# Kernel optimization log

Hardware: AMD Instinct MI355X
Metric: run time of the kernel (lower is better)

The kernel has to match this reference:

```python
"""Bidirectional hybrid encoder trunk: DEPTH post-norm (DeepNorm) layers.

Each layer: one combined input projection of the residual stream x (B,S,D) whose
columns are partitioned among three parallel head groups, which all read the same
(post-normalised) stream:
  A) differential softmax attention, 4 heads (rotary, theta=10000), width 512
  B) FNet Fourier mixing, 4 channel groups of 64: Re(2-D DFT over (positions,
     group channels)) followed by a per-group linear map, width 256
  C) bidirectional gated linear attention (GLA, chunked), 4 heads, width 256;
     one forward and one backward scan with separate low-rank decay gates, summed
Group outputs are concatenated (512+256+256 = D) into ONE output projection, then
x <- LayerNorm(alpha*x + mixer(x)); x <- LayerNorm(alpha*x + SwiGLU(x)).
Input x: (BATCH, SEQ, D_MODEL) float32. Output: (BATCH, SEQ, D_MODEL).
"""
import math
import jax, jax.numpy as jnp
from jax import lax
import numpy as np

D_MODEL = 1024
BATCH = 8
SEQ = 2048
DEPTH = 2

DIFF_HEADS = 4
DIFF_QK_DIM = D_MODEL // 16
DIFF_V_DIM = 2 * DIFF_QK_DIM
DIFF_WIDTH = DIFF_HEADS * DIFF_V_DIM
DIFF_QK_COLS = DIFF_HEADS * 2 * DIFF_QK_DIM
Q_BLOCK = 128
ROPE_THETA = 10000.0
FOURIER_GROUPS = 4
FOURIER_GROUP_DIM = D_MODEL // 16
FOURIER_WIDTH = FOURIER_GROUPS * FOURIER_GROUP_DIM
GLA_HEADS = 4
GLA_V_DIM = D_MODEL // 16
GLA_K_DIM = GLA_V_DIM // 2
GLA_WIDTH = GLA_HEADS * GLA_V_DIM
GLA_K_COLS = GLA_HEADS * GLA_K_DIM
GLA_GATE_RANK = 16
GLA_GATE_TAU = 16.0
GLA_CHUNK = 64
IN_WIDTH = 3 * DIFF_QK_COLS + FOURIER_WIDTH + 2 * GLA_K_COLS + 2 * GLA_WIDTH + 2 * GLA_GATE_RANK
MIX_WIDTH = DIFF_WIDTH + FOURIER_WIDTH + GLA_WIDTH
FFN_HIDDEN = ((math.ceil(8 * D_MODEL / 3) + 255) // 256) * 256
DEEPNORM_ALPHA = (2 * DEPTH) ** 0.25
DEEPNORM_BETA = (8 * DEPTH) ** -0.25
LN_EPS = 1e-5


def layer_norm(x, g, b):
    xf = x.astype(jnp.float32)
    mu = jnp.mean(xf, axis=-1, keepdims=True)
    var = jnp.mean(jnp.square(xf - mu), axis=-1, keepdims=True)
    y = (xf - mu) * lax.rsqrt(var + LN_EPS)
    return (y * g.astype(jnp.float32) + b.astype(jnp.float32)).astype(x.dtype)


def rms_norm(x, g):
    xf = x.astype(jnp.float32)
    y = xf * lax.rsqrt(jnp.mean(jnp.square(xf), axis=-1, keepdims=True) + LN_EPS)
    return (y * g.astype(jnp.float32)).astype(x.dtype)


def rope_tables(seq_len, dim):
    pos = jnp.arange(seq_len, dtype=jnp.float32)
    inv_freq = ROPE_THETA ** (-jnp.arange(0, dim, 2, dtype=jnp.float32) / dim)
    ang = pos[:, None] * inv_freq[None, :]
    return jnp.cos(ang), jnp.sin(ang)


def apply_rope(t, cos, sin):
    tf = t.astype(jnp.float32)
    half = tf.shape[-1] // 2
    t1, t2 = tf[..., :half], tf[..., half:]
    c = cos[None, :, None, None, :]
    s = sin[None, :, None, None, :]
    return jnp.concatenate([t1 * c - t2 * s, t2 * c + t1 * s], axis=-1).astype(t.dtype)


def split_in_proj(h):
    sizes = (DIFF_QK_COLS, DIFF_QK_COLS, DIFF_WIDTH, FOURIER_WIDTH,
             GLA_K_COLS, GLA_K_COLS, GLA_WIDTH, GLA_WIDTH, 2 * GLA_GATE_RANK)
    idx = np.cumsum(sizes)[:-1].tolist()
    return jnp.split(h, idx, axis=-1)


def diff_attention(q, k, v, lam_params, lam_init, g, cos, sin):
    B, S, _ = q.shape
    qh = apply_rope(q.reshape(B, S, DIFF_HEADS, 2, DIFF_QK_DIM), cos, sin)
    kh = apply_rope(k.reshape(B, S, DIFF_HEADS, 2, DIFF_QK_DIM), cos, sin)
    vh = v.reshape(B, S, DIFF_HEADS, DIFF_V_DIM)
    lp = lam_params.astype(jnp.float32)
    lam = jnp.exp(jnp.sum(lp[0] * lp[1])) - jnp.exp(jnp.sum(lp[2] * lp[3])) + lam_init
    scale = DIFF_QK_DIM ** -0.5
    nb = S // Q_BLOCK
    qb = jnp.moveaxis(qh.reshape(B, nb, Q_BLOCK, DIFF_HEADS, 2, DIFF_QK_DIM), 1, 0)

    def block(qi):
        s = jnp.einsum('bqhmd,bkhmd->bhmqk', qi, kh,
                       preferred_element_type=jnp.float32) * scale
        p = jax.nn.softmax(s, axis=-1)
        a = p[:, :, 0] - lam * p[:, :, 1]
        return jnp.einsum('bhqk,bkhe->bqhe', a.astype(vh.dtype), vh)

    o = lax.map(block, qb)
    o = jnp.moveaxis(o, 0, 1).reshape(B, S, DIFF_HEADS, DIFF_V_DIM)
    o = rms_norm(o, g) * (1.0 - lam_init)
    return o.reshape(B, S, DIFF_WIDTH)


def fourier_mix(u, w):
    B, S, _ = u.shape
    uf = u.astype(jnp.float32).reshape(B, S, FOURIER_GROUPS, FOURIER_GROUP_DIM)
    z = jnp.fft.fft2(uf, axes=(1, 3), norm='ortho').real
    y = jnp.einsum('bsgc,gce->bsge', z.astype(u.dtype), w)
    return y.reshape(B, S, FOURIER_WIDTH)


def gla_causal_chunked(q, k, v, g):
    B, H, S, dk = q.shape
    dv = v.shape[-1]
    C = GLA_CHUNK
    N = S // C
    q = q.reshape(B, H, N, C, dk)
    k = k.reshape(B, H, N, C, dk)
    v = v.reshape(B, H, N, C, dv)
    b = lax.cumsum(g.reshape(B, H, N, C, dk), axis=3)
    q_t = q * jnp.exp(b)
    k_t = k * jnp.exp(-b)
    mask = jnp.tril(jnp.ones((C, C), jnp.float32))
    a = jnp.einsum('bhncd,bhned->bhnce', q_t, k_t) * mask
    o_intra = jnp.einsum('bhnce,bhnev->bhncv', a, v)
    b_last = b[:, :, :, -1:, :]
    chunk_kv = jnp.einsum('bhncd,bhncv->bhndv', k * jnp.exp(b_last - b), v)
    chunk_decay = jnp.exp(b_last[:, :, :, 0, :])

    def step(state, inp):
        dec, kv = inp
        return dec[..., None] * state + kv, state

    init = jnp.zeros((B, H, dk, dv), jnp.float32)
    _, s_prev = lax.scan(step, init, (jnp.moveaxis(chunk_decay, 2, 0),
                                      jnp.moveaxis(chunk_kv, 2, 0)))
    s_prev = jnp.moveaxis(s_prev, 0, 2)
    o_inter = jnp.einsum('bhncd,bhndv->bhncv', q_t, s_prev)
    return (o_intra + o_inter).reshape(B, H, S, dv)


def gla_bidirectional(q, k, v, r, z, w2, b2, g):
    B, S, _ = q.shape

    def heads(t, d):
        return t.astype(jnp.float32).reshape(B, S, GLA_HEADS, d).transpose(0, 2, 1, 3)

    qh = heads(q, GLA_K_DIM) * GLA_K_DIM ** -0.5
    kh = heads(k, GLA_K_DIM)
    vh = heads(v, GLA_V_DIM)
    zz = z.astype(jnp.float32).reshape(B, S, 2, GLA_GATE_RANK)
    logit = jnp.einsum('bsdr,drk->dbsk', zz, w2.astype(jnp.float32)) \
        + b2.astype(jnp.float32)[:, None, None, :]
    log_a = jax.nn.log_sigmoid(logit) / GLA_GATE_TAU
    ga_f = heads(log_a[0], GLA_K_DIM)
    ga_b = heads(log_a[1], GLA_K_DIM)
    flip = lambda t: jnp.flip(t, axis=2)
    o_f = gla_causal_chunked(qh, kh, vh, ga_f)
    o_b = flip(gla_causal_chunked(flip(qh), flip(kh), flip(vh), flip(ga_b)))
    o = (o_f + o_b).transpose(0, 2, 1, 3)
    gate = jax.nn.silu(r.astype(jnp.float32)).reshape(B, S, GLA_HEADS, GLA_V_DIM)
    o = rms_norm(o, g) * gate
    return o.reshape(B, S, GLA_WIDTH).astype(q.dtype)


def hybrid_mixer(x, w_in, lam_params, lam_init, diff_g, fourier_w, gla_w2, gla_b2,
                 gla_g, w_out, cos, sin):
    h = jnp.einsum('bsd,de->bse', x, w_in)
    dq, dk, dv, fu, gq, gk, gv, gr, gz = split_in_proj(h)
    o_diff = diff_attention(dq, dk, dv, lam_params, lam_init, diff_g, cos, sin)
    o_four = fourier_mix(fu, fourier_w)
    o_gla = gla_bidirectional(gq, gk, gv, gr, gz, gla_w2, gla_b2, gla_g)
    o = jnp.concatenate([o_diff, o_four.astype(o_diff.dtype), o_gla.astype(o_diff.dtype)], axis=-1)
    return jnp.einsum('bse,ed->bsd', o, w_out)


def swiglu_ffn(x, w_gate, w_up, w_down):
    hg = jnp.einsum('bsd,df->bsf', x, w_gate)
    hu = jnp.einsum('bsd,df->bsf', x, w_up)
    return jnp.einsum('bsf,fd->bsd', jax.nn.silu(hg) * hu, w_down)


def setup_inputs(seed: int = 0) -> dict:
    key = jax.random.key(seed)
    ks = jax.random.split(key, 16)
    f32 = jnp.float32
    nrm = lambda k, shape: jax.random.normal(k, shape, f32)
    x = nrm(ks[0], (BATCH, SEQ, D_MODEL))
    col_scale = jnp.concatenate([
        jnp.ones((2 * DIFF_QK_COLS,), f32),
        jnp.full((DIFF_WIDTH,), DEEPNORM_BETA, f32),
        jnp.ones((FOURIER_WIDTH + 2 * GLA_K_COLS,), f32),
        jnp.full((GLA_WIDTH,), DEEPNORM_BETA, f32),
        jnp.ones((GLA_WIDTH + 2 * GLA_GATE_RANK,), f32)])
    w_in = nrm(ks[1], (DEPTH, D_MODEL, IN_WIDTH)) * (D_MODEL ** -0.5) * col_scale
    diff_lambda = nrm(ks[2], (DEPTH, 4, DIFF_QK_DIM)) * 0.1
    diff_norm_g = 1.0 + 0.02 * nrm(ks[3], (DEPTH, DIFF_V_DIM))
    fourier_w = nrm(ks[4], (DEPTH, FOURIER_GROUPS, FOURIER_GROUP_DIM, FOURIER_GROUP_DIM)) \
        * (FOURIER_GROUP_DIM ** -0.5)
    gla_gate_w2 = nrm(ks[5], (DEPTH, 2, GLA_GATE_RANK, GLA_K_COLS)) * (GLA_GATE_RANK ** -0.5)
    gla_gate_b2 = 0.1 * nrm(ks[6], (DEPTH, 2, GLA_K_COLS))
    gla_norm_g = 1.0 + 0.02 * nrm(ks[7], (DEPTH, GLA_V_DIM))
    w_out = nrm(ks[8], (DEPTH, MIX_WIDTH, D_MODEL)) * (MIX_WIDTH ** -0.5) * DEEPNORM_BETA
    ln1_g = 1.0 + 0.02 * nrm(ks[9], (DEPTH, D_MODEL))
    ln1_b = 0.02 * nrm(ks[10], (DEPTH, D_MODEL))
    ffn_w_gate = nrm(ks[11], (DEPTH, D_MODEL, FFN_HIDDEN)) * (D_MODEL ** -0.5)
    ffn_w_up = nrm(ks[12], (DEPTH, D_MODEL, FFN_HIDDEN)) * (D_MODEL ** -0.5)
    ffn_w_down = nrm(ks[13], (DEPTH, FFN_HIDDEN, D_MODEL)) * (FFN_HIDDEN ** -0.5) * DEEPNORM_BETA
    ln2_g = 1.0 + 0.02 * nrm(ks[14], (DEPTH, D_MODEL))
    ln2_b = 0.02 * nrm(ks[15], (DEPTH, D_MODEL))
    return {"x": x, "w_in": w_in, "diff_lambda": diff_lambda, "diff_norm_g": diff_norm_g,
            "fourier_w": fourier_w, "gla_gate_w2": gla_gate_w2, "gla_gate_b2": gla_gate_b2,
            "gla_norm_g": gla_norm_g, "w_out": w_out, "ln1_g": ln1_g, "ln1_b": ln1_b,
            "ffn_w_gate": ffn_w_gate, "ffn_w_up": ffn_w_up, "ffn_w_down": ffn_w_down,
            "ln2_g": ln2_g, "ln2_b": ln2_b}


def reference(x, w_in, diff_lambda, diff_norm_g, fourier_w, gla_gate_w2, gla_gate_b2,
              gla_norm_g, w_out, ln1_g, ln1_b, ffn_w_gate, ffn_w_up, ffn_w_down,
              ln2_g, ln2_b):
    cos, sin = rope_tables(x.shape[1], DIFF_QK_DIM)
    for l in range(DEPTH):
        lam_init = 0.8 - 0.6 * math.exp(-0.3 * l)
        m = hybrid_mixer(x, w_in[l], diff_lambda[l], lam_init, diff_norm_g[l], fourier_w[l],
                         gla_gate_w2[l], gla_gate_b2[l], gla_norm_g[l], w_out[l], cos, sin)
        x = layer_norm(DEEPNORM_ALPHA * x + m.astype(x.dtype), ln1_g[l], ln1_b[l])
        f = swiglu_ffn(x, ffn_w_gate[l], ffn_w_up[l], ffn_w_down[l])
        x = layer_norm(DEEPNORM_ALPHA * x + f.astype(x.dtype), ln2_g[l], ln2_b[l])
    return x
```

## Files before the change

kernel.hip:

```cpp
#include <hip/hip_runtime.h>
#include <cstdint>
#include <cstdio>
#include <cmath>

typedef unsigned short bf16_t;
namespace cfg {
constexpr int B = 8, S = 2048, D = 1024, T = B * S, L = 2;
constexpr int INW = 2592, NIN = 3072, FF = 2816, NGU = 2 * FF;
constexpr float ALPHA = 1.41421356237309515f;
constexpr float EPS = 1e-5f;
constexpr float QSCALE = 0.125f * 1.4426950408889634f;
constexpr float GQSCALE = 0.17677669529663687f;
constexpr size_t MiB = 1u << 20;
constexpr size_t WS_CTL = 0;
constexpr size_t WS_VEC = 1 * MiB;
constexpr size_t V_ROPEC = WS_VEC, V_ROPES = WS_VEC + 256 * 1024, V_MF = WS_VEC + 512 * 1024;
constexpr size_t V_C1IN = WS_VEC + 768 * 1024, V_C2IN = V_C1IN + 24 * 1024, V_C1GU = V_C2IN + 24 * 1024, V_C2GU = V_C1GU + 44 * 1024;
constexpr size_t WS_WIN = 2 * MiB, WS_WOUT = 14 * MiB, WS_WGU = 18 * MiB, WS_WDN = 40 * MiB, WS_TAB = 51 * MiB;
constexpr size_t SZ_WIN = 6 * MiB, SZ_WOUT = 2 * MiB, SZ_WGU = 11 * MiB, SZ_WDN = 5632 * 1024;
constexpr size_t WS_XB = 67 * MiB;
constexpr size_t WS_Y1 = 99 * MiB, WS_Q = 99 * MiB, WS_K = 115 * MiB, WS_V = 131 * MiB, WS_XT = 147 * MiB;
constexpr size_t WS_ACT = 163 * MiB, WS_GQK = 163 * MiB, WS_GV = 171 * MiB, WS_GR = 179 * MiB, WS_GL = 187 * MiB, WS_OC = 203 * MiB, WS_OF = 235 * MiB;
constexpr size_t WS_ST1 = 251 * MiB, WS_ST2 = 253 * MiB, WS_DEC = 255 * MiB, WS_END = 256 * MiB;
}
// ... 332 lines not shown
    __device__ __forceinline__ void operator()(const f32x4 (&acc)[2][2][4][2], const Unit& u, int wr, int wc, int fr, int fq) const {
        asm volatile("" : "+v"(fr), "+v"(fq));
        const int cw = 32 * wc + 8 * fq;
#pragma unroll
        for (int ai = 0; ai < 2; ++ai)
#pragma unroll
            for (int m = 0; m < 4; ++m) { const int row = u.pm * BM + 128 * ai + 64 * wr + 16 * m + fr; bf16_t* dst = OC + (size_t)(u.pn * 2048 + row) * 1024 + 512 + cw;
                st8(dst, acc[ai][0][m][0], acc[ai][0][m][1]); st8(dst + 128, acc[ai][1][m][0], acc[ai][1][m][1]); }
    }
};
}
namespace att {
using bf16x8 = __attribute__((ext_vector_type(8))) short;
using s16x4  = __attribute__((ext_vector_type(4))) short;
using f32x16 = __attribute__((ext_vector_type(16))) float;
using u32x4  = __attribute__((ext_vector_type(4))) unsigned;
constexpr int NW = 8, QBLK = 32, KVBLK = 64, LD = 512, NT = cfg::S / KVBLK;
constexpr int SHM_V = KVBLK * 128 * 2, SHM_K = KVBLK * 128 * 2, SHM_X = 2 * SHM_V + 2 * SHM_K, SHM_ATTN = SHM_X + NW * 64 * 4;
constexpr float THRL = 6.0f;
#define ATT_KSWZ(row, colB) ((row) * 256 + ((colB) ^ (((row) & 7) << 4)))
#define ATT_SBAR() __builtin_amdgcn_sched_barrier(0)
__device__ __forceinline__ int crow(int r, int hi) { return (r & 3) + 8 * (r >> 2) + 4 * hi; }
__device__ __forceinline__ unsigned cvtpk(float lo, float hi) { unsigned r; asm volatile("v_cvt_pk_bf16_f32 %0, %1, %2" : "=v"(r) : "v"(lo), "v"(hi)); return r; }
__device__ __forceinline__ void partialSM(f32x16& p0, f32x16& p1, float& m_reg, float& alpha) {
  float pmax = p0[0];
#pragma unroll
  for (int r = 1; r < 16; ++r) pmax = fmaxf(pmax, p0[r]);
#pragma unroll
  for (int r = 0; r < 16; ++r) pmax = fmaxf(pmax, p1[r]);
  { auto rr = __builtin_amdgcn_permlane32_swap(__float_as_uint(pmax), __float_as_uint(pmax), false, false); pmax = fmaxf(__uint_as_float(rr[0]), __uint_as_float(rr[1])); }
  float mn;
  if (__builtin_expect(__all(pmax - m_reg <= THRL), 1)) { mn = m_reg; alpha = 1.f; }
  else { mn = fmaxf(m_reg, pmax); alpha = __builtin_amdgcn_exp2f(m_reg - mn); m_reg = mn; }
#pragma unroll
  for (int r = 0; r < 16; ++r) p0[r] = p0[r] - mn;
#pragma unroll
  for (int r = 0; r < 16; ++r) p1[r] = p1[r] - mn;
#pragma unroll
  for (int r = 0; r < 16; ++r) p0[r] = __builtin_amdgcn_exp2f(p0[r]);
}
__device__ __forceinline__ void finishSM(f32x16& p0, f32x16& p1, float alpha, float& l_reg, bf16x8& pa0, bf16x8& pa1, bf16x8& pa2, bf16x8& pa3) {
#pragma unroll
  for (int r = 0; r < 16; ++r) p1[r] = __builtin_amdgcn_exp2f(p1[r]);
  float ps = 0;
#pragma unroll
  for (int r = 0; r < 16; ++r) ps += p0[r];
#pragma unroll
  for (int r = 0; r < 16; ++r) ps += p1[r];
  { auto rr = __builtin_amdgcn_permlane32_swap(__float_as_uint(ps), __float_as_uint(ps), false, false); ps = __uint_as_float(rr[0]) + __uint_as_float(rr[1]); }
  l_reg = l_reg * alpha + ps;
#define ATT_PK4(P, BASE, OUT) do { unsigned a0 = cvtpk(P[BASE + 0], P[BASE + 1]), a1 = cvtpk(P[BASE + 2], P[BASE + 3]);   \
    unsigned b0 = cvtpk(P[BASE + 4], P[BASE + 5]), b1 = cvtpk(P[BASE + 6], P[BASE + 7]);                              \
    auto r0 = __builtin_amdgcn_permlane32_swap(a0, b0, false, false); auto r1 = __builtin_amdgcn_permlane32_swap(a1, b1, false, false); \
    u32x4 w = {r0[0], r1[0], r0[1], r1[1]}; OUT = *reinterpret_cast<bf16x8*>(&w); } while (0)
  ATT_PK4(p0, 0, pa0); ATT_PK4(p0, 8, pa1); ATT_PK4(p1, 0, pa2); ATT_PK4(p1, 8, pa3);
#undef ATT_PK4
}
__device__ __forceinline__ void qkt(f32x16& p0, f32x16& p1, const char* Ks, const bf16x8* qr, int r32, int hi, int mofs) {
  p0 = f32x16{}; p1 = f32x16{};
#pragma unroll
  for (int d0 = 0; d0 < 4; ++d0) { const int cb = (mofs + d0 * 16 + hi * 8) * 2;
    const bf16x8 b0 = *reinterpret_cast<const bf16x8*>(Ks + ATT_KSWZ(r32, cb));
    const bf16x8 b1 = *reinterpret_cast<const bf16x8*>(Ks + ATT_KSWZ(32 + r32, cb));
    p0 = __builtin_amdgcn_mfma_f32_32x32x16_bf16(b0, qr[d0], p0, 0, 0, 0);
    p1 = __builtin_amdgcn_mfma_f32_32x32x16_bf16(b1, qr[d0], p1, 0, 0, 0); }
}
__device__ __forceinline__ int v_st(int k, int c) { const int kk = (k & ~0xC) | ((k & 4) << 1) | ((k & 8) >> 1); return ((kk >> 3) * 4 + (c >> 5)) * 512 + ((kk & 7) * 32 + (c & 31)) * 2; }
__device__ __forceinline__ int v_rd_base(int lane) { return ((lane & 3) << 3) | (((lane >> 2) & 3) << 6) | (((lane >> 4) & 1) << 5) | (((lane >> 5) & 1) << 8); }
constexpr int v_rd_off(int d0, int ks, int half) { return d0 * 512 + ks * 4096 + half * 2048; }
template <int OFF> __device__ __forceinline__ s16x4 tr_read(int vb) { s16x4 r; asm volatile("ds_read_b64_tr_b16 %0, %1 offset:%2" : "=&v"(r) : "v"(vb), "i"(OFF) : "memory"); return r; }
template <int D0> __device__ __forceinline__ void pv_one(f32x16& od, int vb, bf16x8 pa0, bf16x8 pa1, bf16x8 pa2, bf16x8 pa3) {
  const s16x4 l0 = tr_read<v_rd_off(D0, 0, 0)>(vb), h0 = tr_read<v_rd_off(D0, 0, 1)>(vb), l1 = tr_read<v_rd_off(D0, 1, 0)>(vb), h1 = tr_read<v_rd_off(D0, 1, 1)>(vb);
  const s16x4 l2 = tr_read<v_rd_off(D0, 2, 0)>(vb), h2 = tr_read<v_rd_off(D0, 2, 1)>(vb), l3 = tr_read<v_rd_off(D0, 3, 0)>(vb), h3 = tr_read<v_rd_off(D0, 3, 1)>(vb);
  asm volatile("s_waitcnt lgkmcnt(0)" ::: "memory"); ATT_SBAR();
#define ATT_PK(L, H) (bf16x8){L[0], L[1], L[2], L[3], H[0], H[1], H[2], H[3]}
  od = __builtin_amdgcn_mfma_f32_32x32x16_bf16(pa0, ATT_PK(l0, h0), od, 0, 0, 0);
  od = __builtin_amdgcn_mfma_f32_32x32x16_bf16(pa1, ATT_PK(l1, h1), od, 0, 0, 0);
  od = __builtin_amdgcn_mfma_f32_32x32x16_bf16(pa2, ATT_PK(l2, h2), od, 0, 0, 0);
  od = __builtin_amdgcn_mfma_f32_32x32x16_bf16(pa3, ATT_PK(l3, h3), od, 0, 0, 0);
#undef ATT_PK
}
__device__ __forceinline__ void pv_d0(f32x16* o, int vb, bf16x8 pa0, bf16x8 pa1, bf16x8 pa2, bf16x8 pa3) {
  pv_one<0>(o[0], vb, pa0, pa1, pa2, pa3); pv_one<1>(o[1], vb, pa0, pa1, pa2, pa3); pv_one<2>(o[2], vb, pa0, pa1, pa2, pa3); pv_one<3>(o[3], vb, pa0, pa1, pa2, pa3);
}

__device__ __forceinline__ void attn_unit(int b, int h, int qb, const bf16_t* __restrict__ Qg, const bf16_t* __restrict__ Kg, const bf16_t* __restrict__ Vg, bf16_t* __restrict__ OC,
                                          const float* __restrict__ lamp, const float* __restrict__ dgv, int layer, char* lds) {
  int tid_o = threadIdx.x; asm volatile("" : "+v"(tid_o));
  const int tid = tid_o, wid = __builtin_amdgcn_readfirstlane(tid >> 6), lane = tid & 63, r32 = lane & 31, hi = lane >> 5, mp = wid >> 2, wl = wid & 3, mofs = mp * 64;
  char* V_lds = lds; char* K_lds = lds + 2 * SHM_V;
  float* ws = (float*)(lds + SHM_X) + wid * 64; float* li_l = ws; float* al_l = ws + 32;
  float m_reg = -1e30f, l_reg = 0; f32x16 o[4] = {}; bf16x8 qr[4];
  const int q0 = qb * 128 + wl * QBLK;
  const bf16_t* Qw = Qg + (size_t)(b * cfg::S + q0 + r32) * LD + h * 128 + mofs + hi * 8;
#pragma unroll
  for (int d0 = 0; d0 < 4; ++d0) qr[d0] = *reinterpret_cast<const bf16x8*>(Qw + d0 * 16);
  const bf16_t* Kh = Kg + (size_t)b * cfg::S * LD + h * 128; const bf16_t* Vh = Vg + (size_t)b * cfg::S * LD + h * 128;
  const int sr = tid >> 4, sc = (tid & 15) * 8, vst0 = v_st(sr, sc), vst1 = v_st(32 + sr, sc);
  const int vb0 = (int)(uintptr_t)V_lds + v_rd_base(lane);
  struct { bf16x8 vs0, vs1, ks0, ks1; } sr_[2];
#define ATT_SLOAD(i, k0) do { sr_[i].vs0 = *reinterpret_cast<const bf16x8*>(&Vh[(size_t)((k0) + sr) * LD + sc]); sr_[i].vs1 = *reinterpret_cast<const bf16x8*>(&Vh[(size_t)((k0) + 32 + sr) * LD + sc]); \
    sr_[i].ks0 = *reinterpret_cast<const bf16x8*>(&Kh[(size_t)((k0) + sr) * LD + sc]); sr_[i].ks1 = *reinterpret_cast<const bf16x8*>(&Kh[(size_t)((k0) + 32 + sr) * LD + sc]); } while (0)
#define ATT_SWRITE(bf, i) do { *(bf16x8*)(V_lds + (bf) * SHM_V + vst0) = sr_[i].vs0; *(bf16x8*)(V_lds + (bf) * SHM_V + vst1) = sr_[i].vs1; const int kc = sc * 2; \
    *(bf16x8*)(K_lds + (bf) * SHM_K + ATT_KSWZ(sr, kc)) = sr_[i].ks0; *(bf16x8*)(K_lds + (bf) * SHM_K + ATT_KSWZ(32 + sr, kc)) = sr_[i].ks1; } while (0)
#define ATT_SWAIT() asm volatile("s_waitcnt vmcnt(4)" ::: "memory")
#define ATT_RESC(a) do { if (__any((a) < 1.f)) { if (hi == 0) al_l[r32] = (a); asm volatile("s_waitcnt lgkmcnt(0)" ::: "memory"); \
    _Pragma("unroll") for (int d = 0; d < 4; ++d) _Pragma("unroll") for (int r = 0; r < 16; ++r) o[d][r] *= al_l[crow(r, hi)]; } } while (0)
  f32x16 pA0, pA1, pB0, pB1; float alA, alB; bf16x8 pa0, pa1, pa2, pa3;
  ATT_SLOAD(0, 0); asm volatile("s_waitcnt vmcnt(0)" ::: "memory"); ATT_SWRITE(0, 0); __syncthreads();
  qkt(pA0, pA1, K_lds, qr, r32, hi, mofs); partialSM(pA0, pA1, m_reg, alA);
  ATT_SLOAD(1, KVBLK); ATT_SLOAD(0, 2 * KVBLK);
  ATT_SWAIT(); ATT_SWRITE(1, 1); __syncthreads();
  for (int j = 1; j + 1 < NT; j += 2) {
    ATT_SBAR(); qkt(pB0, pB1, K_lds + SHM_K, qr, r32, hi, mofs);
    finishSM(pA0, pA1, alA, l_reg, pa0, pa1, pa2, pa3); ATT_SBAR();
    ATT_SLOAD(1, (j + 2) * KVBLK); ATT_SBAR();
    pv_d0(o, vb0, pa0, pa1, pa2, pa3); partialSM(pB0, pB1, m_reg, alB);
    __syncthreads(); ATT_SWAIT(); ATT_SWRITE(0, 0);
    ATT_RESC(alB); __syncthreads();
    ATT_SBAR(); qkt(pA0, pA1, K_lds, qr, r32, hi, mofs);
    finishSM(pB0, pB1, alB, l_reg, pa0, pa1, pa2, pa3); ATT_SBAR();
    if (j + 3 < NT) ATT_SLOAD(0, (j + 3) * KVBLK); ATT_SBAR();
    pv_d0(o, vb0 + SHM_V, pa0, pa1, pa2, pa3); partialSM(pA0, pA1, m_reg, alA);
    __syncthreads(); ATT_SWAIT(); ATT_SWRITE(1, 1);
    ATT_RESC(alA); __syncthreads();
  }
  ATT_SBAR(); qkt(pB0, pB1, K_lds + SHM_K, qr, r32, hi, mofs);
  finishSM(pA0, pA1, alA, l_reg, pa0, pa1, pa2, pa3); ATT_SBAR();
  pv_d0(o, vb0, pa0, pa1, pa2, pa3); partialSM(pB0, pB1, m_reg, alB);
  __syncthreads(); ATT_RESC(alB);
  finishSM(pB0, pB1, alB, l_reg, pa0, pa1, pa2, pa3); ATT_SBAR();
  pv_d0(o, vb0 + SHM_V, pa0, pa1, pa2, pa3);
  if (hi == 0) li_l[r32] = l_reg; asm volatile("s_waitcnt lgkmcnt(0)" ::: "memory");
  float rli[16];
#pragma unroll
  for (int r = 0; r < 16; ++r) rli[r] = __builtin_amdgcn_rcpf(li_l[crow(r, hi)]);
#pragma unroll
  for (int d0 = 0; d0 < 4; ++d0)
#pragma unroll
    for (int r = 0; r < 16; ++r) o[d0][r] *= rli[r];
  __syncthreads();
  float* X = (float*)lds;
  if (mp == 1) {
#pragma unroll
    for (int r = 0; r < 16; ++r)
#pragma unroll
      for (int d0 = 0; d0 < 4; ++d0) X[(wl * 32 + crow(r, hi)) * 128 + d0 * 32 + r32] = o[d0][r];
  }
  __syncthreads();
  if (mp == 0) {
    int layer_o = __builtin_amdgcn_readfirstlane(layer); asm volatile("" : "+s"(layer_o)); const float lam_init = layer_o == 0 ? 0.2f : 0.35550906759f;
    float lam; { float s1 = lamp[lane] * lamp[64 + lane], s2 = lamp[128 + lane] * lamp[192 + lane];
      s1 = xadd<1>(s1); s2 = xadd<1>(s2); s1 = xadd<2>(s1); s2 = xadd<2>(s2); s1 = xadd<4>(s1); s2 = xadd<4>(s2); s1 = xadd<8>(s1); s2 = xadd<8>(s2); s1 = xadd<16>(s1); s2 = xadd<16>(s2); s1 = xadd<32>(s1); s2 = xadd<32>(s2);
      lam = __expf(s1) - __expf(s2) + lam_init; }
    float gq[4];
#pragma unroll
    for (int d0 = 0; d0 < 4; ++d0) gq[d0] = dgv[d0 * 32 + r32] * (1.f - lam_init);
#pragma unroll
    for (int r = 0; r < 16; ++r) {
      float ssq = 0.f;
#pragma unroll
      for (int d0 = 0; d0 < 4; ++d0) { const float df = o[d0][r] - lam * X[(wl * 32 + crow(r, hi)) * 128 + d0 * 32 + r32]; o[d0][r] = df; ssq += df * df; }
      ssq = xadd<1>(ssq); ssq = xadd<2>(ssq); ssq = xadd<4>(ssq); ssq = xadd<8>(ssq); ssq = xadd<16>(ssq);
      const float rn = rsqrtf(ssq * (1.f / 128.f) + cfg::EPS);
      bf16_t* dst = OC + (size_t)(b * cfg::S + q0 + crow(r, hi)) * 1024 + h * 128 + r32;
#pragma unroll
      for (int d0 = 0; d0 < 4; ++d0) dst[d0 * 32] = (bf16_t)(cvtpk(o[d0][r] * rn * gq[d0], 0.f) & 0xffffu);
    }
  }
  __syncthreads();
#undef ATT_SLOAD
#undef ATT_SWRITE
#undef ATT_SWAIT
#undef ATT_RESC
}
#undef ATT_KSWZ
#undef ATT_SBAR
}
namespace gla {
using att::bf16x8; using att::s16x4; using att::f32x16; using att::u32x4; using att::crow; using att::cvtpk; using att::tr_read;
typedef float f32x4 __attribute__((ext_vector_type(4)));
typedef unsigned u32x2 __attribute__((ext_vector_type(2)));
#define GLAS __attribute__((address_space(3)))
constexpr int KT_STRIDE = 144;
constexpr int A_KT = 0, A_V = 36864, A_BEND = A_V + 32768;
constexpr int B_QT = 0, B_KT = 32768, B_V = 65536, B_SC = 98304;
__device__ __forceinline__ int v_st64(int k, int c) { const int kk = (k & ~0xC) | ((k & 4) << 1) | ((k & 8) >> 1); return ((kk >> 3) * 2 + (c >> 5)) * 512 + ((kk & 7) * 32 + (c & 31)) * 2; }
constexpr int v_off64(int d0, int ks, int half) { return d0 * 512 + ks * 2048 + half * 1024; }
__device__ __forceinline__ float bf2f_(unsigned short v) { return __uint_as_float((unsigned)v << 16); }
__device__ __forceinline__ void load_v_tile(const bf16_t* __restrict__ src, GLAS unsigned char* dst, int lane) {
    u32x4 tv[8];
#pragma unroll
    for (int i = 0; i < 8; ++i) { const int row = (lane >> 3) + 8 * i, ch = lane & 7; tv[i] = *(const u32x4*)(src + (size_t)row * 256 + ch * 8); }
#pragma unroll
    for (int i = 0; i < 8; ++i) { const int row = (lane >> 3) + 8 * i, ch = lane & 7; *(GLAS u32x4*)(dst + v_st64(row, ch * 8)) = tv[i]; }
}
#define GLA_PK(L, H) (bf16x8){L[0], L[1], L[2], L[3], H[0], H[1], H[2], H[3]}
// ... 454 lines not shown
            asm volatile("s_waitcnt vmcnt(0)" ::: "memory");
        } else {
            XB_SPIN(xb_ld(&bar[XB_XGEN(b.x)]) == gen, bar);
            __builtin_amdgcn_fence(__ATOMIC_ACQUIRE, "agent");
            asm volatile("s_waitcnt vmcnt(0)" ::: "memory");
        }
    }
    __syncthreads();
}


#define FILL_RSL(STP) do { pg8::Unit u0_; if (S.next(0, u0_)) { int tq_ = threadIdx.x; asm volatile("" : "+v"(tq_)); const int row_ = u0_.pm * 256 + (tq_ >> 1), hf_ = tq_ & 1; \
    typedef float f32x4_ __attribute__((ext_vector_type(4))); typedef float f32x2_ __attribute__((ext_vector_type(2))); \
    const f32x4_* sp_ = (const f32x4_*)((STP) + (size_t)row_ * 32 + hf_ * 16); const f32x4_ x0 = sp_[0], x1 = sp_[1], x2 = sp_[2], x3 = sp_[3]; \
    float sm_ = ((x0[0] + x0[2]) + (x1[0] + x1[2])) + ((x2[0] + x2[2]) + (x3[0] + x3[2])), sq_ = ((x0[1] + x0[3]) + (x1[1] + x1[3])) + ((x2[1] + x2[3]) + (x3[1] + x3[3])); \
    sm_ = xadd<1>(sm_); sq_ = xadd<1>(sq_); const float mu_ = sm_ * (1.f / 1024.f), rstd_ = rsqrtf(fmaxf(sq_ * (1.f / 1024.f) - mu_ * mu_, 0.f) + EPS); \
    if (hf_ == 0) *(LAS f32x2_*)(ldsl + RSL_OFF + 8 * (tq_ >> 1)) = (f32x2_){rstd_, -rstd_ * mu_}; } \
    __syncthreads(); } while (0)

enum { PH_PRO = 0, PH_IN = 1, PH_ATT = 2, PH_MIXB = 3, PH_OUT = 4, PH_GU = 5, PH_DN = 6, PH_FIN = 13, N_PHASES = 14 };
struct MArgs { const float* in[16]; float* out; unsigned char* ws; int ph_lo, ph_hi, li, pad; };

__global__ void __launch_bounds__(NWAVES * 64, 2) mk_fwd(MArgs a) {
    extern __shared__ __attribute__((aligned(16))) unsigned char lds[];
    LAS unsigned char* ldsl = (LAS unsigned char*)lds;
    volatile LAS unsigned* MISC = (volatile LAS unsigned*)(ldsl + MISC_OFF);
    const int tid = threadIdx.x;
    const int G = gridDim.x, bx = blockIdx.x, vcu = (G % 8 == 0) ? (bx % 8) * (G / 8) + bx / 8 : bx;
    unsigned char* ws = a.ws;
    for (int u = tid; u < (LDS_BYTES - LDSCTL_OFF) / 4; u += NWAVES * 64) ((LAS unsigned*)(ldsl + LDSCTL_OFF))[u] = 0u;
    __syncthreads();
    XcdBarrier bar; bar.bar = (unsigned*)(ws + WS_CTL) + CW_BAR + a.li * XCD_BAR_WORDS; bar.x = 0; bar.st = nullptr;
    if (a.ph_hi - a.ph_lo > 1) bar = xcd_barrier_post((unsigned*)(ws + WS_CTL) + CW_BAR + a.li * XCD_BAR_WORDS, MISC + 8);
    const int G0 = G, bx0 = bx, vcu0 = vcu; unsigned char* const ws0 = ws;
    for (int ph = a.ph_lo; ph < a.ph_hi; ++ph) {
        int G = G0, bx = bx0, vcu = vcu0; unsigned zo = 0u; asm volatile("" : "+s"(G), "+s"(bx), "+s"(vcu), "+s"(zo)); unsigned char* ws = ws0 + zo;
        const int l = (ph >= 1 && ph <= 12) ? (ph - 1) / 6 : 0;
        const int kind = (ph == 0) ? PH_PRO : (ph == PH_FIN ? PH_FIN : 1 + (ph - 1) % 6);
        if (kind == PH_PRO) {
            { pro::Inputs pin{a.in[0], a.in[1], a.in[4], a.in[5], a.in[8], a.in[9], a.in[10], a.in[11], a.in[12], a.in[13], a.in[14], a.in[15]}; pro::prologue(ws, pin, ldsl + RING_OFF, vcu, G); }
        } else if (kind == PH_IN) {
            pg8::Gemm g{(const bf16_t*)(ws + WS_XB), (const bf16_t*)(ws + WS_WIN + l * SZ_WIN), T, NIN, D}; pg8::StaticOrder S; S.init(T, NIN, G, bx);
            if (l) FILL_RSL((const float*)(ws + WS_ST2));
            pg8::FEpiIn E{ws, a.in[6] + l * 256, l, (const LAS float*)(ldsl + RSL_OFF)};
            pg8::gemm_phase<pg8::FEpiIn, pg8::StaticOrder, true, true>(ldsl + RING_OFF, g, S, E);
        } else if (kind == PH_ATT) {
            for (int i = 0; i < 2; ++i) { const int idx = vcu * 2 + i; if (idx >= 512) break; const int bh = idx >> 4, qb = idx & 15;
// ... 73 lines not shown
```

Before: 1.260 ms.

## Restructure diff-attention loop: MFMA row-sum, split K/V staging, balanced epilogue

Rewrites the differential-attention inner loop. Row sums of P are now computed by an extra MFMA against a ones vector instead of VALU reductions, and the softmax tracks a running max offset so the subtraction is skipped in the common case. K/V loads from global memory are split between the two wave groups, and K/V LDS reads are software-pipelined with explicit lgkmcnt waits interleaved with the MFMAs. The epilogue now splits the differential combine and RMS norm evenly across both wave groups, staging the output through LDS so stores are coalesced. In exchange it adds more barriers, more register pressure, and more intricate synchronisation that must stay correct.

```diff
diff --git a/kernel.hip b/kernel.hip
--- a/kernel.hip
+++ b/kernel.hip
@@ -378,33 +378,23 @@
 #define ATT_SBAR() __builtin_amdgcn_sched_barrier(0)
 __device__ __forceinline__ int crow(int r, int hi) { return (r & 3) + 8 * (r >> 2) + 4 * hi; }
 __device__ __forceinline__ unsigned cvtpk(float lo, float hi) { unsigned r; asm volatile("v_cvt_pk_bf16_f32 %0, %1, %2" : "=v"(r) : "v"(lo), "v"(hi)); return r; }
-__device__ __forceinline__ void partialSM(f32x16& p0, f32x16& p1, float& m_reg, float& alpha) {
-  float pmax = p0[0];
-#pragma unroll
-  for (int r = 1; r < 16; ++r) pmax = fmaxf(pmax, p0[r]);
-#pragma unroll
-  for (int r = 0; r < 16; ++r) pmax = fmaxf(pmax, p1[r]);
+__device__ __forceinline__ void softmaxP(f32x16& p0, f32x16& p1, float& m_reg, f32x16& negm, float& alpha, bool first, bf16x8& pa0, bf16x8& pa1, bf16x8& pa2, bf16x8& pa3) {
+#define ATT_M3(a, b, c) fmaxf(fmaxf(a, b), c)
+  const float t0 = ATT_M3(p0[0], p0[1], p0[2]), t1 = ATT_M3(p0[3], p0[4], p0[5]), t2 = ATT_M3(p0[6], p0[7], p0[8]), t3 = ATT_M3(p0[9], p0[10], p0[11]), t4 = ATT_M3(p0[12], p0[13], p0[14]);
+  const float t5 = ATT_M3(p0[15], p1[0], p1[1]), t6 = ATT_M3(p1[2], p1[3], p1[4]), t7 = ATT_M3(p1[5], p1[6], p1[7]), t8 = ATT_M3(p1[8], p1[9], p1[10]), t9 = ATT_M3(p1[11], p1[12], p1[13]);
+  const float u0 = ATT_M3(t0, t1, t2), u1 = ATT_M3(t3, t4, t5), u2 = ATT_M3(t6, t7, t8), u3 = ATT_M3(t9, p1[14], p1[15]);
+  float pmax = fmaxf(fmaxf(u0, u1), fmaxf(u2, u3));
+#undef ATT_M3
   { auto rr = __builtin_amdgcn_permlane32_swap(__float_as_uint(pmax), __float_as_uint(pmax), false, false); pmax = fmaxf(__uint_as_float(rr[0]), __uint_as_float(rr[1])); }
-  float mn;
-  if (__builtin_expect(__all(pmax - m_reg <= THRL), 1)) { mn = m_reg; alpha = 1.f; }
-  else { mn = fmaxf(m_reg, pmax); alpha = __builtin_amdgcn_exp2f(m_reg - mn); m_reg = mn; }
-#pragma unroll
-  for (int r = 0; r < 16; ++r) p0[r] = p0[r] - mn;
-#pragma unroll
-  for (int r = 0; r < 16; ++r) p1[r] = p1[r] - mn;
+  const float thr = first ? -3.0e38f : THRL;
+  if (__builtin_expect(__all(pmax <= thr), 1)) { alpha = 1.f; }
+  else { const float dl = first ? pmax : fmaxf(pmax, 0.f); alpha = first ? 0.f : __builtin_amdgcn_exp2f(-dl); m_reg += dl;
+#pragma unroll
+    for (int r = 0; r < 16; ++r) { p0[r] -= dl; p1[r] -= dl; negm[r] = -m_reg; } }
 #pragma unroll
   for (int r = 0; r < 16; ++r) p0[r] = __builtin_amdgcn_exp2f(p0[r]);
-}
-__device__ __forceinline__ void finishSM(f32x16& p0, f32x16& p1, float alpha, float& l_reg, bf16x8& pa0, bf16x8& pa1, bf16x8& pa2, bf16x8& pa3) {
 #pragma unroll
   for (int r = 0; r < 16; ++r) p1[r] = __builtin_amdgcn_exp2f(p1[r]);
-  float ps = 0;
-#pragma unroll
-  for (int r = 0; r < 16; ++r) ps += p0[r];
-#pragma unroll
-  for (int r = 0; r < 16; ++r) ps += p1[r];
-  { auto rr = __builtin_amdgcn_permlane32_swap(__float_as_uint(ps), __float_as_uint(ps), false, false); ps = __uint_as_float(rr[0]) + __uint_as_float(rr[1]); }
-  l_reg = l_reg * alpha + ps;
 #define ATT_PK4(P, BASE, OUT) do { unsigned a0 = cvtpk(P[BASE + 0], P[BASE + 1]), a1 = cvtpk(P[BASE + 2], P[BASE + 3]);   \
     unsigned b0 = cvtpk(P[BASE + 4], P[BASE + 5]), b1 = cvtpk(P[BASE + 6], P[BASE + 7]);                              \
     auto r0 = __builtin_amdgcn_permlane32_swap(a0, b0, false, false); auto r1 = __builtin_amdgcn_permlane32_swap(a1, b1, false, false); \
@@ -412,123 +402,146 @@
   ATT_PK4(p0, 0, pa0); ATT_PK4(p0, 8, pa1); ATT_PK4(p1, 0, pa2); ATT_PK4(p1, 8, pa3);
 #undef ATT_PK4
 }
-__device__ __forceinline__ void qkt(f32x16& p0, f32x16& p1, const char* Ks, const bf16x8* qr, int r32, int hi, int mofs) {
-  p0 = f32x16{}; p1 = f32x16{};
-#pragma unroll
-  for (int d0 = 0; d0 < 4; ++d0) { const int cb = (mofs + d0 * 16 + hi * 8) * 2;
-    const bf16x8 b0 = *reinterpret_cast<const bf16x8*>(Ks + ATT_KSWZ(r32, cb));
-    const bf16x8 b1 = *reinterpret_cast<const bf16x8*>(Ks + ATT_KSWZ(32 + r32, cb));
-    p0 = __builtin_amdgcn_mfma_f32_32x32x16_bf16(b0, qr[d0], p0, 0, 0, 0);
-    p1 = __builtin_amdgcn_mfma_f32_32x32x16_bf16(b1, qr[d0], p1, 0, 0, 0); }
+template <int OFF> __device__ __forceinline__ bf16x8 k_read(int ka) { bf16x8 r; asm volatile("ds_read_b128 %0, %1 offset:%2" : "=&v"(r) : "v"(ka), "i"(OFF) : "memory"); return r; }
+template <int KB> __device__ __forceinline__ void k_load2(bf16x8* kf, int ka0, int ka1) {
+  kf[0] = k_read<KB * SHM_K>(ka0); kf[1] = k_read<KB * SHM_K + 8192>(ka0); kf[2] = k_read<KB * SHM_K>(ka1); kf[3] = k_read<KB * SHM_K + 8192>(ka1);
+}
+__device__ __forceinline__ void qk_mma2(f32x16& p0, f32x16& p1, const bf16x8* kf, bf16x8 q0, bf16x8 q1) {
+  p0 = __builtin_amdgcn_mfma_f32_32x32x16_bf16(kf[0], q0, p0, 0, 0, 0); p1 = __builtin_amdgcn_mfma_f32_32x32x16_bf16(kf[1], q0, p1, 0, 0, 0);
+  p0 = __builtin_amdgcn_mfma_f32_32x32x16_bf16(kf[2], q1, p0, 0, 0, 0); p1 = __builtin_amdgcn_mfma_f32_32x32x16_bf16(kf[3], q1, p1, 0, 0, 0);
 }
 __device__ __forceinline__ int v_st(int k, int c) { const int kk = (k & ~0xC) | ((k & 4) << 1) | ((k & 8) >> 1); return ((kk >> 3) * 4 + (c >> 5)) * 512 + ((kk & 7) * 32 + (c & 31)) * 2; }
 __device__ __forceinline__ int v_rd_base(int lane) { return ((lane & 3) << 3) | (((lane >> 2) & 3) << 6) | (((lane >> 4) & 1) << 5) | (((lane >> 5) & 1) << 8); }
 constexpr int v_rd_off(int d0, int ks, int half) { return d0 * 512 + ks * 4096 + half * 2048; }
 template <int OFF> __device__ __forceinline__ s16x4 tr_read(int vb) { s16x4 r; asm volatile("ds_read_b64_tr_b16 %0, %1 offset:%2" : "=&v"(r) : "v"(vb), "i"(OFF) : "memory"); return r; }
-template <int D0> __device__ __forceinline__ void pv_one(f32x16& od, int vb, bf16x8 pa0, bf16x8 pa1, bf16x8 pa2, bf16x8 pa3) {
-  const s16x4 l0 = tr_read<v_rd_off(D0, 0, 0)>(vb), h0 = tr_read<v_rd_off(D0, 0, 1)>(vb), l1 = tr_read<v_rd_off(D0, 1, 0)>(vb), h1 = tr_read<v_rd_off(D0, 1, 1)>(vb);
-  const s16x4 l2 = tr_read<v_rd_off(D0, 2, 0)>(vb), h2 = tr_read<v_rd_off(D0, 2, 1)>(vb), l3 = tr_read<v_rd_off(D0, 3, 0)>(vb), h3 = tr_read<v_rd_off(D0, 3, 1)>(vb);
-  asm volatile("s_waitcnt lgkmcnt(0)" ::: "memory"); ATT_SBAR();
+struct VF { s16x4 l[4], h[4]; };
+template <int KS> __device__ __forceinline__ void vf_load(VF& f, int vb) {
+  f.l[0] = tr_read<v_rd_off(0, KS, 0)>(vb); f.h[0] = tr_read<v_rd_off(0, KS, 1)>(vb); f.l[1] = tr_read<v_rd_off(1, KS, 0)>(vb); f.h[1] = tr_read<v_rd_off(1, KS, 1)>(vb);
+  f.l[2] = tr_read<v_rd_off(2, KS, 0)>(vb); f.h[2] = tr_read<v_rd_off(2, KS, 1)>(vb); f.l[3] = tr_read<v_rd_off(3, KS, 0)>(vb); f.h[3] = tr_read<v_rd_off(3, KS, 1)>(vb);
+}
+__device__ __forceinline__ void pv_step(f32x16* o, bf16x8 pa, const VF& f) {
 #define ATT_PK(L, H) (bf16x8){L[0], L[1], L[2], L[3], H[0], H[1], H[2], H[3]}
-  od = __builtin_amdgcn_mfma_f32_32x32x16_bf16(pa0, ATT_PK(l0, h0), od, 0, 0, 0);
-  od = __builtin_amdgcn_mfma_f32_32x32x16_bf16(pa1, ATT_PK(l1, h1), od, 0, 0, 0);
-  od = __builtin_amdgcn_mfma_f32_32x32x16_bf16(pa2, ATT_PK(l2, h2), od, 0, 0, 0);
-  od = __builtin_amdgcn_mfma_f32_32x32x16_bf16(pa3, ATT_PK(l3, h3), od, 0, 0, 0);
+  o[0] = __builtin_amdgcn_mfma_f32_32x32x16_bf16(pa, ATT_PK(f.l[0], f.h[0]), o[0], 0, 0, 0);
+  o[1] = __builtin_amdgcn_mfma_f32_32x32x16_bf16(pa, ATT_PK(f.l[1], f.h[1]), o[1], 0, 0, 0);
+  o[2] = __builtin_amdgcn_mfma_f32_32x32x16_bf16(pa, ATT_PK(f.l[2], f.h[2]), o[2], 0, 0, 0);
+  o[3] = __builtin_amdgcn_mfma_f32_32x32x16_bf16(pa, ATT_PK(f.l[3], f.h[3]), o[3], 0, 0, 0);
 #undef ATT_PK
 }
-__device__ __forceinline__ void pv_d0(f32x16* o, int vb, bf16x8 pa0, bf16x8 pa1, bf16x8 pa2, bf16x8 pa3) {
-  pv_one<0>(o[0], vb, pa0, pa1, pa2, pa3); pv_one<1>(o[1], vb, pa0, pa1, pa2, pa3); pv_one<2>(o[2], vb, pa0, pa1, pa2, pa3); pv_one<3>(o[3], vb, pa0, pa1, pa2, pa3);
-}
-
+#define ATT_LWAIT(n) do { asm volatile("s_waitcnt lgkmcnt(" #n ")" ::: "memory"); ATT_SBAR(); } while (0)
+template <int MP> __device__ __forceinline__ void att_give(const f32x16* o, float* Xw, int r32, int hi) {
+  constexpr int RG = MP ? 0 : 8;
+#pragma unroll
+  for (int rr = 0; rr < 8; ++rr)
+#pragma unroll
+    for (int d0 = 0; d0 < 4; ++d0) Xw[(crow(RG + rr, hi) & 15) * 128 + d0 * 32 + r32] = o[d0][RG + rr];
+}
+template <int MP> __device__ __forceinline__ void att_fin(const f32x16* o, const float* Xr, float lam, const float (&gq)[4], bf16_t* OCw, int r32, int hi, int lane) {
+  constexpr int RK = MP ? 8 : 0;
+  unsigned pk[8][4];
+#pragma unroll
+  for (int rr = 0; rr < 8; ++rr) { const int lr = crow(RK + rr, hi) & 15;
+    float df[4], ssq = 0.f;
+#pragma unroll
+    for (int d0 = 0; d0 < 4; ++d0) { const float x = Xr[lr * 128 + d0 * 32 + r32]; df[d0] = MP ? x - lam * o[d0][RK + rr] : o[d0][RK + rr] - lam * x; ssq += df[d0] * df[d0]; }
+    ssq = xadd<1>(ssq); ssq = xadd<2>(ssq); ssq = xadd<4>(ssq); ssq = xadd<8>(ssq); ssq = xadd<16>(ssq);
+    const float rn = rsqrtf(ssq * (1.f / 128.f) + cfg::EPS);
+#pragma unroll
+    for (int d0 = 0; d0 < 4; ++d0) pk[rr][d0] = cvtpk(df[d0] * rn * gq[d0], 0.f); }
+  char* stg = (char*)Xr;
+#pragma unroll
+  for (int rr = 0; rr < 8; ++rr) { const int lr = crow(RK + rr, hi) & 15;
+#pragma unroll
+    for (int d0 = 0; d0 < 4; ++d0) *(unsigned short*)(stg + lr * 272 + (d0 * 32 + r32) * 2) = (unsigned short)pk[rr][d0]; }
+#pragma unroll
+  for (int i = 0; i < 4; ++i) { const int c = lane + 64 * i, row = c >> 4, cc = c & 15;
+    const u32x4 v = *(const u32x4*)(stg + row * 272 + cc * 16); *(u32x4*)(OCw + (size_t)row * 1024 + cc * 8) = v; }
+}
 __device__ __forceinline__ void attn_unit(int b, int h, int qb, const bf16_t* __restrict__ Qg, const bf16_t* __restrict__ Kg, const bf16_t* __restrict__ Vg, bf16_t* __restrict__ OC,
                                           const float* __restrict__ lamp, const float* __restrict__ dgv, int layer, char* lds) {
   int tid_o = threadIdx.x; asm volatile("" : "+v"(tid_o));
   const int tid = tid_o, wid = __builtin_amdgcn_readfirstlane(tid >> 6), lane = tid & 63, r32 = lane & 31, hi = lane >> 5, mp = wid >> 2, wl = wid & 3, mofs = mp * 64;
   char* V_lds = lds; char* K_lds = lds + 2 * SHM_V;
-  float* ws = (float*)(lds + SHM_X) + wid * 64; float* li_l = ws; float* al_l = ws + 32;
-  float m_reg = -1e30f, l_reg = 0; f32x16 o[4] = {}; bf16x8 qr[4];
+  float* ws = (float*)(lds + SHM_X) + wid * 64; float* al_l = ws + 32;
+  float m_reg = 0.f; f32x16 o[4] = {}, ol = {}, negm = {}; bf16x8 qr[4];
   const int q0 = qb * 128 + wl * QBLK;
   const bf16_t* Qw = Qg + (size_t)(b * cfg::S + q0 + r32) * LD + h * 128 + mofs + hi * 8;
 #pragma unroll
   for (int d0 = 0; d0 < 4; ++d0) qr[d0] = *reinterpret_cast<const bf16x8*>(Qw + d0 * 16);
   const bf16_t* Kh = Kg + (size_t)b * cfg::S * LD + h * 128; const bf16_t* Vh = Vg + (size_t)b * cfg::S * LD + h * 128;
-  const int sr = tid >> 4, sc = (tid & 15) * 8, vst0 = v_st(sr, sc), vst1 = v_st(32 + sr, sc);
   const int vb0 = (int)(uintptr_t)V_lds + v_rd_base(lane);
-  struct { bf16x8 vs0, vs1, ks0, ks1; } sr_[2];
-#define ATT_SLOAD(i, k0) do { sr_[i].vs0 = *reinterpret_cast<const bf16x8*>(&Vh[(size_t)((k0) + sr) * LD + sc]); sr_[i].vs1 = *reinterpret_cast<const bf16x8*>(&Vh[(size_t)((k0) + 32 + sr) * LD + sc]); \
-    sr_[i].ks0 = *reinterpret_cast<const bf16x8*>(&Kh[(size_t)((k0) + sr) * LD + sc]); sr_[i].ks1 = *reinterpret_cast<const bf16x8*>(&Kh[(size_t)((k0) + 32 + sr) * LD + sc]); } while (0)
-#define ATT_SWRITE(bf, i) do { *(bf16x8*)(V_lds + (bf) * SHM_V + vst0) = sr_[i].vs0; *(bf16x8*)(V_lds + (bf) * SHM_V + vst1) = sr_[i].vs1; const int kc = sc * 2; \
-    *(bf16x8*)(K_lds + (bf) * SHM_K + ATT_KSWZ(sr, kc)) = sr_[i].ks0; *(bf16x8*)(K_lds + (bf) * SHM_K + ATT_KSWZ(32 + sr, kc)) = sr_[i].ks1; } while (0)
-#define ATT_SWAIT() asm volatile("s_waitcnt vmcnt(4)" ::: "memory")
+  const int ka0 = (int)(uintptr_t)K_lds + ATT_KSWZ(r32, (mofs + hi * 8) * 2);
+  const bf16x8 ones = {0x3F80, 0x3F80, 0x3F80, 0x3F80, 0x3F80, 0x3F80, 0x3F80, 0x3F80};
+  const int gt = tid & 255, gr = gt >> 4, gc = (gt & 15) * 8;
+  const bf16_t* gsrc = (mp ? Kh : Vh) + (size_t)gr * LD + gc;
+  char* gdst = mp ? K_lds + ATT_KSWZ(gr, gc * 2) : V_lds + v_st(gr, gc);
+  const int tofs = mp ? 2 : 0;
+  bf16x8 st_[2][4];
+#define ATT_GLOAD(i, t) do { const int t_ = (t) < NT ? (t) : NT - 1;     \
+    _Pragma("unroll") for (int q_ = 0; q_ < 4; ++q_) st_[i][q_] = *reinterpret_cast<const bf16x8*>(gsrc + (size_t)(t_ * 64 + 16 * q_) * LD); } while (0)
+#define ATT_GWRITE(i, t) do { asm volatile("s_waitcnt vmcnt(4)" ::: "memory"); if ((t) < NT) { \
+    _Pragma("unroll") for (int q_ = 0; q_ < 4; ++q_) *(bf16x8*)(gdst + (i) * 16384 + q_ * 4096) = st_[i][q_]; } } while (0)
 #define ATT_RESC(a) do { if (__any((a) < 1.f)) { if (hi == 0) al_l[r32] = (a); asm volatile("s_waitcnt lgkmcnt(0)" ::: "memory"); \
-    _Pragma("unroll") for (int d = 0; d < 4; ++d) _Pragma("unroll") for (int r = 0; r < 16; ++r) o[d][r] *= al_l[crow(r, hi)]; } } while (0)
-  f32x16 pA0, pA1, pB0, pB1; float alA, alB; bf16x8 pa0, pa1, pa2, pa3;
-  ATT_SLOAD(0, 0); asm volatile("s_waitcnt vmcnt(0)" ::: "memory"); ATT_SWRITE(0, 0); __syncthreads();
-  qkt(pA0, pA1, K_lds, qr, r32, hi, mofs); partialSM(pA0, pA1, m_reg, alA);
-  ATT_SLOAD(1, KVBLK); ATT_SLOAD(0, 2 * KVBLK);
-  ATT_SWAIT(); ATT_SWRITE(1, 1); __syncthreads();
-  for (int j = 1; j + 1 < NT; j += 2) {
-    ATT_SBAR(); qkt(pB0, pB1, K_lds + SHM_K, qr, r32, hi, mofs);
-    finishSM(pA0, pA1, alA, l_reg, pa0, pa1, pa2, pa3); ATT_SBAR();
-    ATT_SLOAD(1, (j + 2) * KVBLK); ATT_SBAR();
-    pv_d0(o, vb0, pa0, pa1, pa2, pa3); partialSM(pB0, pB1, m_reg, alB);
-    __syncthreads(); ATT_SWAIT(); ATT_SWRITE(0, 0);
-    ATT_RESC(alB); __syncthreads();
-    ATT_SBAR(); qkt(pA0, pA1, K_lds, qr, r32, hi, mofs);
-    finishSM(pB0, pB1, alB, l_reg, pa0, pa1, pa2, pa3); ATT_SBAR();
-    if (j + 3 < NT) ATT_SLOAD(0, (j + 3) * KVBLK); ATT_SBAR();
-    pv_d0(o, vb0 + SHM_V, pa0, pa1, pa2, pa3); partialSM(pA0, pA1, m_reg, alA);
-    __syncthreads(); ATT_SWAIT(); ATT_SWRITE(1, 1);
-    ATT_RESC(alA); __syncthreads();
+    _Pragma("unroll") for (int r = 0; r < 16; ++r) { const float a_ = al_l[crow(r, hi)]; ol[r] *= a_; _Pragma("unroll") for (int d = 0; d < 4; ++d) o[d][r] *= a_; } } } while (0)
+  f32x16 s0, s1; float al; bf16x8 pa0, pa1, pa2, pa3, kf[8]; VF f0, f1;
+#define ATT_VSEG(I, p) do { ATT_GWRITE(I, (p) + tofs); ATT_GLOAD(I, (p) + tofs + 2); ATT_SBAR(); \
+    softmaxP(s0, s1, m_reg, negm, al, (p) == 0, pa0, pa1, pa2, pa3); ATT_RESC(al); } while (0)
+#define ATT_OL(pa) ol = __builtin_amdgcn_mfma_f32_32x32x16_bf16(pa, ones, ol, 0, 0, 0)
+#define ATT_QK(KB) do { k_load2<KB>(kf, ka0, ka0 ^ 32); k_load2<KB>(kf + 4, ka0 ^ 64, ka0 ^ 96); ATT_LWAIT(4); s0 = negm; s1 = negm; qk_mma2(s0, s1, kf, qr[0], qr[1]); ATT_LWAIT(0); qk_mma2(s0, s1, kf + 4, qr[2], qr[3]); ATT_SBAR(); } while (0)
+#define ATT_MSEG(VB, KB, QK) do { vf_load<0>(f0, vb0 + (VB) * SHM_V); vf_load<1>(f1, vb0 + (VB) * SHM_V); ATT_SBAR(); \
+    ATT_LWAIT(8); pv_step(o, pa0, f0); ATT_OL(pa0); vf_load<2>(f0, vb0 + (VB) * SHM_V); \
+    ATT_LWAIT(8); pv_step(o, pa1, f1); ATT_OL(pa1); vf_load<3>(f1, vb0 + (VB) * SHM_V); \
+    if constexpr (QK) { k_load2<KB>(kf, ka0, ka0 ^ 32); ATT_LWAIT(12); } else ATT_LWAIT(8); \
+    pv_step(o, pa2, f0); ATT_OL(pa2); \
+    if constexpr (QK) ATT_LWAIT(4); else ATT_LWAIT(0); \
+    pv_step(o, pa3, f1); ATT_OL(pa3); \
+    if constexpr (QK) { k_load2<KB>(kf + 4, ka0 ^ 64, ka0 ^ 96); ATT_LWAIT(4); s0 = negm; s1 = negm; qk_mma2(s0, s1, kf, qr[0], qr[1]); ATT_LWAIT(0); qk_mma2(s0, s1, kf + 4, qr[2], qr[3]); } ATT_SBAR(); } while (0)
+  { const int kr = tid >> 4, kc = (tid & 15) * 8;
+    const bf16x8 k0 = *reinterpret_cast<const bf16x8*>(&Kh[(size_t)kr * LD + kc]), k1 = *reinterpret_cast<const bf16x8*>(&Kh[(size_t)(32 + kr) * LD + kc]);
+    const bf16x8 k2 = *reinterpret_cast<const bf16x8*>(&Kh[(size_t)(64 + kr) * LD + kc]), k3 = *reinterpret_cast<const bf16x8*>(&Kh[(size_t)(96 + kr) * LD + kc]);
+    ATT_GLOAD(0, tofs); ATT_GLOAD(1, tofs + 1);
+    asm volatile("s_waitcnt vmcnt(8)" ::: "memory");
+    *(bf16x8*)(K_lds + ATT_KSWZ(kr, kc * 2)) = k0; *(bf16x8*)(K_lds + ATT_KSWZ(32 + kr, kc * 2)) = k1;
+    *(bf16x8*)(K_lds + SHM_K + ATT_KSWZ(kr, kc * 2)) = k2; *(bf16x8*)(K_lds + SHM_K + ATT_KSWZ(32 + kr, kc * 2)) = k3; }
+  __syncthreads();
+  if (mp) __syncthreads();
+  ATT_QK(0); __syncthreads();
+  for (int p = 0; p + 2 < NT; p += 2) {
+    ATT_VSEG(0, p);           __syncthreads();
+    ATT_MSEG(0, 1, true);     __syncthreads();
+    ATT_VSEG(1, p + 1);       __syncthreads();
+    ATT_MSEG(1, 0, true);     __syncthreads();
   }
-  ATT_SBAR(); qkt(pB0, pB1, K_lds + SHM_K, qr, r32, hi, mofs);
-  finishSM(pA0, pA1, alA, l_reg, pa0, pa1, pa2, pa3); ATT_SBAR();
-  pv_d0(o, vb0, pa0, pa1, pa2, pa3); partialSM(pB0, pB1, m_reg, alB);
-  __syncthreads(); ATT_RESC(alB);
-  finishSM(pB0, pB1, alB, l_reg, pa0, pa1, pa2, pa3); ATT_SBAR();
-  pv_d0(o, vb0 + SHM_V, pa0, pa1, pa2, pa3);
-  if (hi == 0) li_l[r32] = l_reg; asm volatile("s_waitcnt lgkmcnt(0)" ::: "memory");
-  float rli[16];
-#pragma unroll
-  for (int r = 0; r < 16; ++r) rli[r] = __builtin_amdgcn_rcpf(li_l[crow(r, hi)]);
-#pragma unroll
-  for (int d0 = 0; d0 < 4; ++d0)
-#pragma unroll
-    for (int r = 0; r < 16; ++r) o[d0][r] *= rli[r];
+  ATT_VSEG(0, NT - 2);   __syncthreads();
+  ATT_MSEG(0, 1, true);   __syncthreads();
+  ATT_VSEG(1, NT - 1);   __syncthreads();
+  ATT_MSEG(1, 0, false);  __syncthreads();
+  if (!mp) __syncthreads();
+#pragma unroll
+  for (int r = 0; r < 16; ++r) { const float rl = __builtin_amdgcn_rcpf(ol[r]);
+#pragma unroll
+    for (int d0 = 0; d0 < 4; ++d0) o[d0][r] *= rl; }
   __syncthreads();
   float* X = (float*)lds;
-  if (mp == 1) {
-#pragma unroll
-    for (int r = 0; r < 16; ++r)
-#pragma unroll
-      for (int d0 = 0; d0 < 4; ++d0) X[(wl * 32 + crow(r, hi)) * 128 + d0 * 32 + r32] = o[d0][r];
-  }
+  const float* Xr = X + wid * 2048; float* Xw = X + (wid ^ 4) * 2048;
+  int layer_o = __builtin_amdgcn_readfirstlane(layer); asm volatile("" : "+s"(layer_o)); const float lam_init = layer_o == 0 ? 0.2f : 0.35550906759f;
+  if (mp == 0) att_give<0>(o, Xw, r32, hi); else att_give<1>(o, Xw, r32, hi);
+  float lam; { float s1 = lamp[lane] * lamp[64 + lane], s2 = lamp[128 + lane] * lamp[192 + lane];
+    s1 = xadd<1>(s1); s2 = xadd<1>(s2); s1 = xadd<2>(s1); s2 = xadd<2>(s2); s1 = xadd<4>(s1); s2 = xadd<4>(s2); s1 = xadd<8>(s1); s2 = xadd<8>(s2); s1 = xadd<16>(s1); s2 = xadd<16>(s2); s1 = xadd<32>(s1); s2 = xadd<32>(s2);
+    lam = __expf(s1) - __expf(s2) + lam_init; }
+  float gq[4];
+#pragma unroll
+  for (int d0 = 0; d0 < 4; ++d0) gq[d0] = dgv[d0 * 32 + r32] * (1.f - lam_init);
   __syncthreads();
-  if (mp == 0) {
-    int layer_o = __builtin_amdgcn_readfirstlane(layer); asm volatile("" : "+s"(layer_o)); const float lam_init = layer_o == 0 ? 0.2f : 0.35550906759f;
-    float lam; { float s1 = lamp[lane] * lamp[64 + lane], s2 = lamp[128 + lane] * lamp[192 + lane];
-      s1 = xadd<1>(s1); s2 = xadd<1>(s2); s1 = xadd<2>(s1); s2 = xadd<2>(s2); s1 = xadd<4>(s1); s2 = xadd<4>(s2); s1 = xadd<8>(s1); s2 = xadd<8>(s2); s1 = xadd<16>(s1); s2 = xadd<16>(s2); s1 = xadd<32>(s1); s2 = xadd<32>(s2);
-      lam = __expf(s1) - __expf(s2) + lam_init; }
-    float gq[4];
-#pragma unroll
-    for (int d0 = 0; d0 < 4; ++d0) gq[d0] = dgv[d0 * 32 + r32] * (1.f - lam_init);
-#pragma unroll
-    for (int r = 0; r < 16; ++r) {
-      float ssq = 0.f;
-#pragma unroll
-      for (int d0 = 0; d0 < 4; ++d0) { const float df = o[d0][r] - lam * X[(wl * 32 + crow(r, hi)) * 128 + d0 * 32 + r32]; o[d0][r] = df; ssq += df * df; }
-      ssq = xadd<1>(ssq); ssq = xadd<2>(ssq); ssq = xadd<4>(ssq); ssq = xadd<8>(ssq); ssq = xadd<16>(ssq);
-      const float rn = rsqrtf(ssq * (1.f / 128.f) + cfg::EPS);
-      bf16_t* dst = OC + (size_t)(b * cfg::S + q0 + crow(r, hi)) * 1024 + h * 128 + r32;
-#pragma unroll
-      for (int d0 = 0; d0 < 4; ++d0) dst[d0 * 32] = (bf16_t)(cvtpk(o[d0][r] * rn * gq[d0], 0.f) & 0xffffu);
-    }
-  }
+  bf16_t* OCw = OC + (size_t)(b * cfg::S + q0 + 16 * mp) * 1024 + h * 128;
+  if (mp == 0) att_fin<0>(o, Xr, lam, gq, OCw, r32, hi, lane); else att_fin<1>(o, Xr, lam, gq, OCw, r32, hi, lane);
   __syncthreads();
-#undef ATT_SLOAD
-#undef ATT_SWRITE
-#undef ATT_SWAIT
+#undef ATT_GLOAD
+#undef ATT_GWRITE
+#undef ATT_VSEG
+#undef ATT_MSEG
 #undef ATT_RESC
+#undef ATT_OL
+#undef ATT_QK
 }
 #undef ATT_KSWZ
 #undef ATT_SBAR
@@ -1029,7 +1042,7 @@
 struct MArgs { const float* in[16]; float* out; unsigned char* ws; int ph_lo, ph_hi, li, pad; };
 
 __global__ void __launch_bounds__(NWAVES * 64, 2) mk_fwd(MArgs a) {
-    extern __shared__ __attribute__((aligned(16))) unsigned char lds[];
+    extern __shared__ __attribute__((aligned(128))) unsigned char lds[];
     LAS unsigned char* ldsl = (LAS unsigned char*)lds;
     volatile LAS unsigned* MISC = (volatile LAS unsigned*)(ldsl + MISC_OFF);
     const int tid = threadIdx.x;
```

Measured after the change: 1.241 ms. No clear change (-1.5%).
